# Performance work log

Hardware: AMD Instinct MI355X
Metric: run time of the kernel (lower is better)

The kernel has to match this reference:

```python
import jax
import jax.numpy as jnp
from jax import lax
import numpy as np

D_MODEL = 1024
BATCH = 2
SEQ = 16384
DEPTH = 4

GRID_W = 64
CTX_LEN = 256
HEAD_DIM = 64
SCALE = HEAD_DIM ** -0.5
ROPE_HALF = HEAD_DIM // 2
ROPE_FREQS = HEAD_DIM // 4
ROPE_THETA = 10000.0
Q_BLOCK = 128
A_HEADS = 8
A_KV_HEADS = 2
B_HEADS = 8
B_KV_HEADS = 2
WINDOW = 128
C_HEADS = 8
NA_ROWS = 8
NA_COLS = 16
D_HEADS = 8
DECAY_LORA = 64
ICLR_LORA = 64
GATE_LORA = 128
GN_EPS = 64e-5
RMS_EPS = 1e-6
NEG_INF = -1e30
FFN_HIDDEN = -(-8 * D_MODEL // (3 * 256)) * 256

A_Q = A_HEADS * HEAD_DIM
A_KV = A_KV_HEADS * HEAD_DIM
B_Q = B_HEADS * HEAD_DIM
B_KV = B_KV_HEADS * HEAD_DIM
C_W = C_HEADS * HEAD_DIM
D_W = D_HEADS * HEAD_DIM
EVEN_WIDTHS = (A_Q, A_KV, A_KV, B_Q, B_KV, B_KV)
EVEN_IN = A_Q + 2 * A_KV + B_Q + 2 * B_KV
EVEN_MIX = A_Q + B_Q
D_SHIFT_W = 3 * D_W + DECAY_LORA + ICLR_LORA + GATE_LORA
ODD_IN = 3 * C_W + D_SHIFT_W
ODD_MIX = C_W + D_W
N_EVEN = (DEPTH + 1) // 2
N_ODD = DEPTH // 2


def _split(t, widths):
    return jnp.split(t, [int(o) for o in np.cumsum(widths)[:-1]], axis=-1)


def rms_norm(t, gain):
    tf = t.astype(jnp.float32)
    tf = tf * lax.rsqrt(jnp.mean(tf * tf, axis=-1, keepdims=True) + RMS_EPS)
    return (tf * gain.astype(jnp.float32)).astype(t.dtype)


def modulate(t, shift, scale):
    return t * (1 + scale) + shift


def heads(t, n):
    return t.reshape(t.shape[:-1] + (n, HEAD_DIM))


def group(q, n_kv):
    return q.reshape(q.shape[:2] + (n_kv, q.shape[2] // n_kv, HEAD_DIM))


def axial_rope_tables(n_tokens):
    t = jnp.arange(n_tokens, dtype=jnp.int32)
    row = (t // GRID_W).astype(jnp.float32)
    col = (t % GRID_W).astype(jnp.float32)
    inv = ROPE_THETA ** (-jnp.arange(ROPE_FREQS, dtype=jnp.float32) / ROPE_FREQS)
    ang = jnp.concatenate([row[:, None] * inv, col[:, None] * inv], axis=-1)
    return jnp.cos(ang), jnp.sin(ang)


def apply_rope(t, cos, sin):
    c = cos[None, :, None, :].astype(t.dtype)
    s = sin[None, :, None, :].astype(t.dtype)
    t1, t2 = t[..., :ROPE_HALF], t[..., ROPE_HALF:]
    return jnp.concatenate([t1 * c - t2 * s, t1 * s + t2 * c], axis=-1)


def _sink_column(sink, shape):
    col = sink.astype(jnp.float32).reshape(1, shape[1], shape[2], 1, 1)
    return jnp.broadcast_to(col, shape[:-1] + (1,))


def dense_attention(q, k, v, sink=None):
    B, L, HKV, G, _ = q.shape
    n = k.shape[1]
    s = jnp.einsum('bqkgd,bnkd->bkgqn', q, k, preferred_element_type=jnp.float32) * SCALE
    if sink is not None:
        s = jnp.concatenate([s, _sink_column(sink, s.shape)], axis=-1)
    p = jax.nn.softmax(s, axis=-1)[..., :n].astype(v.dtype)
    return jnp.einsum('bkgqn,bnkd->bqkgd', p, v).reshape(B, L, HKV * G * HEAD_DIM)


def global_attention(q, k, v, kc, vc):
    B, S, HKV, G, _ = q.shape
    nblk = S // Q_BLOCK
    keys = jnp.concatenate([k, kc], axis=1)
    vals = jnp.concatenate([v, vc], axis=1)
    qb = jnp.moveaxis(q.reshape(B, nblk, Q_BLOCK, HKV, G, HEAD_DIM), 1, 0)

    def block(qblk):
        s = jnp.einsum('bqkgd,bnkd->bkgqn', qblk, keys, preferred_element_type=jnp.float32) * SCALE
        p = jax.nn.softmax(s, axis=-1).astype(vals.dtype)
        return jnp.einsum('bkgqn,bnkd->bqkgd', p, vals)

    o = lax.map(block, qb)
    return jnp.moveaxis(o, 0, 1).reshape(B, S, HKV * G * HEAD_DIM)


def window_attention(q, k, v, kc, vc, sink):
    B, S, HKV, G, _ = q.shape
    nblk = S // Q_BLOCK
    span = Q_BLOCK + 2 * WINDOW
    n_ctx = kc.shape[1]
    pad = ((0, 0), (WINDOW, WINDOW), (0, 0), (0, 0))
    kp, vp = jnp.pad(k, pad), jnp.pad(v, pad)
    qb = jnp.moveaxis(q.reshape(B, nblk, Q_BLOCK, HKV, G, HEAD_DIM), 1, 0)
    qi = jnp.arange(Q_BLOCK)[:, None]
    kj = jnp.arange(span)[None, :]
    band = jnp.abs(kj - WINDOW - qi) <= WINDOW

    def block(args):
        qblk, start = args
        ks = lax.dynamic_slice_in_dim(kp, start, span, axis=1)
        vs = lax.dynamic_slice_in_dim(vp, start, span, axis=1)
        pos = start - WINDOW + kj
        valid = band & (pos >= 0) & (pos < S)
        s_loc = jnp.einsum('bqkgd,bnkd->bkgqn', qblk, ks, preferred_element_type=jnp.float32) * SCALE
        s_loc = jnp.where(valid, s_loc, NEG_INF)
        s_ctx = jnp.einsum('bqkgd,bnkd->bkgqn', qblk, kc, preferred_element_type=jnp.float32) * SCALE
        s = jnp.concatenate([s_loc, s_ctx, _sink_column(sink, s_loc.shape)], axis=-1)
        p = jax.nn.softmax(s, axis=-1).astype(v.dtype)
        return (jnp.einsum('bkgqn,bnkd->bqkgd', p[..., :span], vs)
                + jnp.einsum('bkgqn,bnkd->bqkgd', p[..., span:span + n_ctx], vc))

    o = lax.map(block, (qb, jnp.arange(nblk) * Q_BLOCK))
    return jnp.moveaxis(o, 0, 1).reshape(B, S, HKV * G * HEAD_DIM)


def neighborhood_attention(q, k, v, kc, vc, rpb):
    B, S, H, _ = q.shape
    rows = S // GRID_W
    kr = min(NA_ROWS, rows)
    n_loc = kr * NA_COLS
    qg = jnp.moveaxis(q.reshape(B, rows, GRID_W, H, HEAD_DIM), 1, 0)
    kg = k.reshape(B, rows, GRID_W, H, HEAD_DIM)
    vg = v.reshape(B, rows, GRID_W, H, HEAD_DIM)
    col = jnp.arange(GRID_W)
    col_idx = jnp.clip(col - NA_COLS // 2, 0, GRID_W - NA_COLS)[:, None] + jnp.arange(NA_COLS)[None, :]
    dcol = col_idx - col[:, None] + NA_COLS - 1
    row_start = jnp.clip(jnp.arange(rows) - kr // 2, 0, rows - kr)

    def block(args):
        q_row, r, rs = args
        ks = lax.dynamic_slice_in_dim(kg, rs, kr, axis=1)[:, :, col_idx]
        vs = lax.dynamic_slice_in_dim(vg, rs, kr, axis=1)[:, :, col_idx]
        drow = rs + jnp.arange(kr) - r + NA_ROWS - 1
        bias = rpb[:, drow[None, :, None], dcol[:, None, :]].astype(jnp.float32)
        s_loc = jnp.einsum('bchd,bicjhd->bhcij', q_row, ks, preferred_element_type=jnp.float32) * SCALE + bias
        s_ctx = jnp.einsum('bchd,bnhd->bhcn', q_row, kc, preferred_element_type=jnp.float32) * SCALE
        s = jnp.concatenate([s_loc.reshape(B, H, GRID_W, n_loc), s_ctx], axis=-1)
        p = jax.nn.softmax(s, axis=-1).astype(v.dtype)
        p_loc = p[..., :n_loc].reshape(B, H, GRID_W, kr, NA_COLS)
        return (jnp.einsum('bhcij,bicjhd->bchd', p_loc, vs)
                + jnp.einsum('bhcn,bnhd->bchd', p[..., n_loc:], vc))

    o = lax.map(block, (qg, jnp.arange(rows), row_start))
    return jnp.moveaxis(o, 0, 1).reshape(B, S, H * HEAD_DIM)


def centred_shift_mix(z, mu):
    zp = jnp.pad(z, ((0, 0), (1, 1), (0, 0)))
    return z + (0.5 * (zp[:, :-2] + zp[:, 2:]) - z) * mu


def rwkv7_inputs(zd, w0, w2, a0, a2, g2, k_k, k_a):
    r, k, v, wd, ad, gd = _split(zd, (D_W, D_W, D_W, DECAY_LORA, ICLR_LORA, GATE_LORA))
    g = jax.nn.sigmoid(gd) @ g2
    kk = heads(k * k_k, D_HEADS).astype(jnp.float32)
    kk = kk / jnp.maximum(jnp.sqrt(jnp.sum(kk * kk, axis=-1, keepdims=True)), 1e-12)
    decay, kd, av = [], [], []
    for d in range(2):
        w = -jax.nn.softplus(-(w0[d] + jnp.tanh(wd) @ w2[d])) - 0.5
        a = jax.nn.sigmoid(a0[d] + ad @ a2[d])
        decay.append(heads(jnp.exp(-jnp.exp(w.astype(jnp.float32))), D_HEADS))
        kd.append(heads(k * (1 + (a - 1) * k_a), D_HEADS))
        av.append(heads(a, D_HEADS))
    return {"r": heads(r, D_HEADS), "v": heads(v, D_HEADS), "kk": kk, "g": g,
            "decay": decay, "k": kd, "a": av}


def wkv7_scan(state0, p, d, reverse, emit):
    seq = [p["decay"][d], p["k"][d], p["v"], p["kk"], p["a"][d]] + ([p["r"]] if emit else [])
    xs = tuple(jnp.moveaxis(t.astype(jnp.float32), 1, 0) for t in seq)

    def step(S, inp):
        w_t, k_t, v_t, kk_t, a_t = inp[:5]
        sa = jnp.einsum('bhvk,bhk->bhv', S, kk_t)
        S = (S * w_t[:, :, None, :] - sa[..., None] * (kk_t * a_t)[:, :, None, :]
             + v_t[..., None] * k_t[:, :, None, :])
        return S, (jnp.einsum('bhvk,bhk->bhv', S, inp[5]) if emit else None)

    S, ys = lax.scan(step, state0, xs, reverse=reverse)
    return S, (jnp.moveaxis(ys, 0, 1) if emit else None)


def rwkv7_readout(y, p, r_k, ln_w, ln_b):
    B, L, H, N = y.shape
    mean = jnp.mean(y, axis=-1, keepdims=True)
    var = jnp.mean(jnp.square(y - mean), axis=-1, keepdims=True)
    yn = ((y - mean) * lax.rsqrt(var + GN_EPS)).reshape(B, L, H * N)
    yn = yn * ln_w.astype(jnp.float32) + ln_b.astype(jnp.float32)
    r = p["r"].astype(jnp.float32)
    ksum = (p["k"][0] + p["k"][1]).astype(jnp.float32)
    bonus = jnp.sum(r * ksum * r_k.astype(jnp.float32), axis=-1, keepdims=True) * p["v"].astype(jnp.float32)
    return (yn + bonus.reshape(B, L, H * N)) * p["g"].astype(jnp.float32)


def even_mixer(h, hc, w_in, w_out, q_gain, k_gain, sink, cos, sin, need_ctx):
    qa, ka, va, qb, kb, vb = _split(h @ w_in, EVEN_WIDTHS)
    qca, kca, vca, qcb, kcb, vcb = _split(hc @ w_in, EVEN_WIDTHS)
    qa = apply_rope(rms_norm(heads(qa, A_HEADS), q_gain), cos, sin)
    ka = apply_rope(rms_norm(heads(ka, A_KV_HEADS), k_gain), cos, sin)
    kca = rms_norm(heads(kca, A_KV_HEADS), k_gain)
    va, vca = heads(va, A_KV_HEADS), heads(vca, A_KV_HEADS)
    qb = apply_rope(heads(qb, B_HEADS), cos, sin)
    kb = apply_rope(heads(kb, B_KV_HEADS), cos, sin)
    kcb, vb, vcb = heads(kcb, B_KV_HEADS), heads(vb, B_KV_HEADS), heads(vcb, B_KV_HEADS)
    y_a = global_attention(group(qa, A_KV_HEADS), ka, va, kca, vca)
    y_b = window_attention(group(qb, B_KV_HEADS), kb, vb, kcb, vcb, sink)
    y = jnp.concatenate([y_a, y_b], axis=-1) @ w_out
    if not need_ctx:
        return y, None
    qca = rms_norm(heads(qca, A_HEADS), q_gain)
    yc_a = dense_attention(group(qca, A_KV_HEADS), kca, vca)
    yc_b = dense_attention(group(heads(qcb, B_HEADS), B_KV_HEADS), kcb, vcb, sink)
    return y, jnp.concatenate([yc_a, yc_b], axis=-1) @ w_out


def odd_mixer(h, hc, w_in, w_out, rpb, mu, w0, w2, a0, a2, g2, k_k, k_a, r_k, ln_w, ln_b, need_ctx):
    q, k, v, zd = _split(h @ w_in, (C_W, C_W, C_W, D_SHIFT_W))
    qc, kc, vc, zdc = _split(hc @ w_in, (C_W, C_W, C_W, D_SHIFT_W))
# ... rest of the reference not shown
```

## Files before the change

kernel.hip:

```cpp
#include <hip/hip_runtime.h>
#include <hip/hip_cooperative_groups.h>
#include <cstdio>
#include <cstdint>
namespace cg = cooperative_groups;

#define DEV __device__ __forceinline__
typedef unsigned short u16;
typedef short bf16x8 __attribute__((ext_vector_type(8)));
typedef float f32x4 __attribute__((ext_vector_type(4)));
typedef const __attribute__((address_space(4))) float* cfp;
typedef const __attribute__((address_space(4))) unsigned* cup;

constexpr int DM = 1024, NB = 2, SEQ = 16384, NCTX = 256, RPB = SEQ + NCTX, MROWS = NB * RPB;
constexpr int FFH = 2816, ZDW = 1792;
constexpr float LOG2E = 1.4426950408889634f;
constexpr int NTHR = 512, NWAVE = 8;
constexpr int LDS_BYTES = 132096;

constexpr size_t MiB = 1u << 20;
constexpr size_t OFF_MOD = 0;
constexpr size_t OFF_ROPE = 512 * 1024;
constexpr size_t OFF_XC = 1 * MiB;
constexpr size_t OFF_WB = 3 * MiB;
constexpr size_t OFF_AO = 29 * MiB;
// ... 747 lines not shown
    int qtok[4], qhead[4]; bf16x8 qf[4][2];
#pragma unroll
    for (int i = 0; i < 4; ++i) {
        qtok[i] = gqa ? blk * 16 + qi : blk * 64 + i * 16 + qi; qhead[i] = gqa ? hk * 4 + i : hk;
        const size_t m = rowb + (qctx ? SEQ : 0) + qtok[i];
        const u16* qp = QB + m * pitch + qcol + qhead[i] * 64 + quad * 8;
        qf[i][0] = *(const bf16x8*)qp; qf[i][1] = *(const bf16x8*)(qp + 32);
    }
    f32x4 o[4][4]; float mrun[4], lrun[4];
#pragma unroll
    for (int i = 0; i < 4; ++i) {
#pragma unroll
        for (int d = 0; d < 4; ++d) o[i][d] = (f32x4){0.f, 0.f, 0.f, 0.f};
        if (mode == 1) { mrun[i] = sinkp[qhead[i]] * LOG2E; lrun[i] = (quad == 0) ? 1.f : 0.f; } else { mrun[i] = -1e30f; lrun[i] = 0.f; }
    }
    const u16* Kb = QB + kcol + hk * 64; const u16* Vb = QB + vcol + hk * 64;
    int n_local, ustart, rs = 0;
    if (qctx) { n_local = 0; ustart = 0; }
    else if (mode == 0) { n_local = RPB / 32; ustart = 0; }
    else if (mode == 1) { n_local = 9; ustart = blk * 16 - 128; }
    else { rs = min(max(blk - 4, 0), 248); n_local = 16; ustart = rs * 64; }
    const int n_ctx = (mode == 0 && !qctx) ? 0 : 8;
    for (int tt = 0; tt < n_local + n_ctx; ++tt) {
        const bool loc = tt < n_local;
        const int u0 = loc ? ustart + 32 * tt : SEQ + 32 * (tt - n_local);
        const bool masked = loc && mode != 0;
        bf16x8 kf[2][2];
#pragma unroll
        for (int kt = 0; kt < 2; ++kt) {
            const int u = min(max(u0 + kt * 16 + qi, 0), RPB - 1);
            const u16* kp = Kb + (rowb + u) * pitch + quad * 8;
            kf[kt][0] = *(const bf16x8*)kp; kf[kt][1] = *(const bf16x8*)(kp + 32);
        }
#pragma unroll
        for (int c = 0; c < 4; ++c) {
            const int idx = c * 64 + lane, key = idx >> 3, dc = idx & 7;
            const int u = min(max(u0 + key, 0), RPB - 1);
            const uint4 v = *(const uint4*)(Vb + (rowb + u) * pitch + dc * 8);
            *(uint4*)(sV + key * 72 + dc * 8) = v;
        }
        bf16x8 vf[4];
#pragma unroll
        for (int dt = 0; dt < 4; ++dt)
#pragma unroll
            for (int jj = 0; jj < 8; ++jj) {
                const int key = (jj < 4) ? quad * 4 + jj : 16 + quad * 4 + (jj - 4);
                vf[dt][jj] = (short)sV[key * 72 + dt * 16 + qi];
            }
#pragma unroll
        for (int i = 0; i < 4; ++i) {
            f32x4 s0 = (f32x4){0.f, 0.f, 0.f, 0.f}, s1 = (f32x4){0.f, 0.f, 0.f, 0.f};
            s0 = __builtin_amdgcn_mfma_f32_16x16x32_bf16(kf[0][0], qf[i][0], s0, 0, 0, 0);
            s0 = __builtin_amdgcn_mfma_f32_16x16x32_bf16(kf[0][1], qf[i][1], s0, 0, 0, 0);
            s1 = __builtin_amdgcn_mfma_f32_16x16x32_bf16(kf[1][0], qf[i][0], s1, 0, 0, 0);
            s1 = __builtin_amdgcn_mfma_f32_16x16x32_bf16(kf[1][1], qf[i][1], s1, 0, 0, 0);
            float sc[8];
#pragma unroll
            for (int j = 0; j < 4; ++j) { sc[j] = s0[j] * SCL; sc[4 + j] = s1[j] * SCL; }
            if (masked) {
                const int t = qtok[i];
#pragma unroll
                for (int e = 0; e < 8; ++e) {
                    const int u = u0 + (e >> 2) * 16 + quad * 4 + (e & 3);
                    if (mode == 1) {
                        const int dd = t - u;
                        const bool ok = (u >= 0) && (u < SEQ) && (dd <= 128) && (dd >= -128);
                        if (!ok) sc[e] = -INFINITY;
                    } else {
                        const int c = t & 63, r = t >> 6, ur = u >> 6, uc = u & 63;
                        const int cst = min(max(c - 8, 0), 48);
                        const bool ok = (uc >= cst) && (uc < cst + 16);
                        const int dr = min(max(ur - r + 7, 0), 14), dcx = min(max(uc - c + 15, 0), 30);
                        const float bias = rpb[(qhead[i] * 15 + dr) * 31 + dcx];
                        sc[e] = ok ? sc[e] + bias * LOG2E : -INFINITY;
                    }
                }
            }
            float mx = fmaxf(fmaxf(fmaxf(sc[0], sc[1]), fmaxf(sc[2], sc[3])), fmaxf(fmaxf(sc[4], sc[5]), fmaxf(sc[6], sc[7])));
            mx = fmaxf(mx, __shfl_xor(mx, 16)); mx = fmaxf(mx, __shfl_xor(mx, 32));
            const float mn = fmaxf(mrun[i], mx);
            const float al = __builtin_amdgcn_exp2f(mrun[i] - mn);
            mrun[i] = mn;
            float pe[8], ps = 0.f;
#pragma unroll
            for (int e = 0; e < 8; ++e) { pe[e] = __builtin_amdgcn_exp2f(sc[e] - mn); ps += pe[e]; }
            lrun[i] = lrun[i] * al + ps;
            union { unsigned u[4]; bf16x8 v; } pf;
            pf.u[0] = pk2(pe[0], pe[1]); pf.u[1] = pk2(pe[2], pe[3]); pf.u[2] = pk2(pe[4], pe[5]); pf.u[3] = pk2(pe[6], pe[7]);
#pragma unroll
            for (int dt = 0; dt < 4; ++dt) {
                o[i][dt] = o[i][dt] * al;
                o[i][dt] = __builtin_amdgcn_mfma_f32_16x16x32_bf16(vf[dt], pf.v, o[i][dt], 0, 0, 0);
            }
        }
    }
#pragma unroll
    for (int i = 0; i < 4; ++i) {
        float l = lrun[i]; l += __shfl_xor(l, 16); l += __shfl_xor(l, 32);
        const float inv = 1.f / l;
        const size_t m = rowb + (qctx ? SEQ : 0) + qtok[i];
        u16* op = AO + m * DM + ocol + qhead[i] * 64 + quad * 4;
#pragma unroll
        for (int dt = 0; dt < 4; ++dt) {
            uint2 w; w.x = pk2(o[i][dt][0] * inv, o[i][dt][1] * inv); w.y = pk2(o[i][dt][2] * inv, o[i][dt][3] * inv);
            *(uint2*)(op + dt * 16) = w;
        }
    }
}

DEV void phase_attn_even(PPtr p, int li, char* lds) {
    {
        const attn_body::bf16* RAWb = (const attn_body::bf16*)(p->ws + OFF_RAW); attn_body::bf16* AOb = (attn_body::bf16*)(p->ws + OFF_AO);
        const int G = gridDim.x, bx = blockIdx.x;
        if (G == 256) {
            const int vcu = (bx & 7) * 32 + (bx >> 3); const int x = vcu >> 5, combo = x >> 1, sub = (x & 1) * 32 + (vcu & 31);
            for (int i = 0; i < 4; ++i) attn_body::attn_unit<8>(combo >> 1, (combo & 1) * 4 + i, sub, RAWb, RAWb + 512, RAWb + 640, AOb, lds);
        } else {
            for (int u = bx; u < 1024; u += G) attn_body::attn_unit<8>(u >> 9, (u >> 6) & 7, u & 63, RAWb, RAWb + 512, RAWb + 640, AOb, lds);
        }
    }
    const int wave = tidx() >> 6, gw = blockIdx.x * NWAVE + wave, ngw = gridDim.x * NWAVE;
    u16* sV = (u16*)lds + wave * (32 * 72);
    const u16* RAW = (const u16*)(p->ws + OFF_RAW); u16* AO = (u16*)(p->ws + OFF_AO);
    const float* sink = p->in[12] + li * 8;
    for (int t = gw; t < 4224; t += ngw) {
        if (t < 4096) attn_wave<1, false>(RAW, 1536, 768, 1280, 1408, AO, 512, t >> 11, (t >> 10) & 1, t & 1023, sink, nullptr, sV);
        else if (t < 4160) { const int u = t - 4096; attn_wave<0, true>(RAW, 1536, 0, 512, 640, AO, 0, u >> 5, (u >> 4) & 1, u & 15, nullptr, nullptr, sV); }
        else { const int u = t - 4160; attn_wave<1, true>(RAW, 1536, 768, 1280, 1408, AO, 512, u >> 5, (u >> 4) & 1, u & 15, sink, nullptr, sV); }
    }
}
DEV void phase_attn_odd(PPtr p, int li, char* lds) {
    const int wave = tidx() >> 6, gw = blockIdx.x * NWAVE + wave, ngw = gridDim.x * NWAVE;
    u16* sV = (u16*)lds + wave * (32 * 72);
    const u16* QKV = (const u16*)(p->ws + OFF_RAW); u16* AO = (u16*)(p->ws + OFF_AO);
    const float* rpb = p->in[15] + li * 8 * 15 * 31;
    for (int t = gw; t < 4160; t += ngw) {
        if (t < 4096) attn_wave<2, false>(QKV, 1536, 0, 512, 1024, AO, 0, t >> 11, (t >> 8) & 7, t & 255, nullptr, rpb, sV);
        else { const int u = t - 4096; attn_wave<2, true>(QKV, 1536, 0, 512, 1024, AO, 0, u >> 5, (u >> 2) & 7, u & 3, nullptr, rpb, sV); }
    }
}

DEV float shiftmix_at(const u16* ZDb, int pp, int ch, float mu) {
    const bool lat = pp < SEQ; const int lo = lat ? 0 : SEQ, hi = lat ? SEQ : RPB;
    const u16* zc = ZDb + (size_t)pp * ZDW + ch;
    const float z = bf2f(zc[0]);
    const float a = (pp - 1 >= lo) ? bf2f(zc[-ZDW]) : 0.f, c = (pp + 1 < hi) ? bf2f(zc[ZDW]) : 0.f;
    return z + (0.5f * (a + c) - z) * mu;
}
DEV void phase_rwkv_prep(PPtr p, int li, int bb) {
    const int tid = tidx(), lane = tid & 63, gw = blockIdx.x * NWAVE + (tid >> 6), ngw = gridDim.x * NWAVE;
    const u16* ZDb = (const u16*)(p->ws + OFF_ZD) + (size_t)bb * RPB * ZDW;
    const float* mu = p->in[16] + li * ZDW; const float* kkw = p->in[22] + li * 512;
    u16* R = (u16*)(p->ws + OFF_R); u16* KK = (u16*)(p->ws + OFF_KK); u16* V = (u16*)(p->ws + OFF_V); u16* LA = (u16*)(p->ws + OFF_LA);
    {
        u16* LB = (u16*)(p->ws + OFF_PU);
        const float* w2 = p->in[18] + (size_t)li * 2 * 64 * 512; const float* a2 = p->in[20] + (size_t)li * 2 * 64 * 512; const float* g2 = p->in[21] + (size_t)li * 128 * 512;
        for (int idx = gw * 64 + lane; idx < 2560 * 32; idx += ngw * 64) {
            const int n = idx >> 5, kc = (idx & 31) * 8, type = n >> 9, nn = n & 511;
            float f[8];
#pragma unroll
            for (int e = 0; e < 8; ++e) {
                const int k = kc + e; float x = 0.f;
                if (type < 2) { if (k < 64) x = w2[((size_t)type * 64 + k) * 512 + nn]; }
                else if (type < 4) { if (k >= 64 && k < 128) x = a2[((size_t)(type - 2) * 64 + (k - 64)) * 512 + nn]; }
                else { if (k >= 128) x = g2[(size_t)(k - 128) * 512 + nn]; }
                f[e] = x;
            }
            *(uint4*)(LB + (size_t)n * 256 + kc) = pack8(f);
        }
    }
    {
        float4* Yz = (float4*)(p->ws + OFF_Y0); const float4 z = {0.f, 0.f, 0.f, 0.f};
        for (size_t i = (size_t)gw * 64 + lane; i < (size_t)RPB * 512 / 4; i += (size_t)ngw * 64) Yz[i] = z;
    }
    for (int pp = gw; pp < RPB; pp += ngw) {
        const bool lat = pp < SEQ; const int lo = lat ? 0 : SEQ, hi = lat ? SEQ : RPB;
        const bool hp = pp - 1 >= lo, hn = pp + 1 < hi;
        const u16* zc = ZDb + (size_t)pp * ZDW;
#pragma unroll
        for (int j = 0; j < 4; ++j) {
            const int c8 = lane + 64 * j;
            if (j == 3 && lane >= 32) break;
            const int ch = 8 * c8;
            float z[8], a[8], c[8], zs[8];
            unpack8(*(const uint4*)(zc + ch), z);
            if (hp) unpack8(*(const uint4*)(zc - ZDW + ch), a); else { for (int e = 0; e < 8; ++e) a[e] = 0.f; }
            if (hn) unpack8(*(const uint4*)(zc + ZDW + ch), c); else { for (int e = 0; e < 8; ++e) c[e] = 0.f; }
            const float4 m0 = *(const float4*)(mu + ch), m1 = *(const float4*)(mu + ch + 4);
            const float mm[8] = {m0.x, m0.y, m0.z, m0.w, m1.x, m1.y, m1.z, m1.w};
#pragma unroll
            for (int e = 0; e < 8; ++e) zs[e] = z[e] + (0.5f * (a[e] + c[e]) - z[e]) * mm[e];
            if (j == 0) *(uint4*)(R + (size_t)pp * 512 + ch) = pack8(zs);
            else if (j == 1) {
                const float4 k0 = *(const float4*)(kkw + ch - 512), k1 = *(const float4*)(kkw + ch - 512 + 4);
                const float kw[8] = {k0.x, k0.y, k0.z, k0.w, k1.x, k1.y, k1.z, k1.w};
                float t[8], ss = 0.f;
#pragma unroll
                for (int e = 0; e < 8; ++e) { t[e] = zs[e] * kw[e]; ss += t[e] * t[e]; }
                ss += __shfl_xor(ss, 1); ss += __shfl_xor(ss, 2); ss += __shfl_xor(ss, 4);
                const float inv = 1.f / fmaxf(sqrtf(ss), 1e-12f);
#pragma unroll
                for (int e = 0; e < 8; ++e) t[e] *= inv;
                *(uint4*)(KK + (size_t)pp * 512 + ch - 512) = pack8(t);
            } else if (j == 2) *(uint4*)(V + (size_t)pp * 512 + ch - 1024) = pack8(zs);
            else {
                float o[8];
#pragma unroll
                for (int e = 0; e < 8; ++e) o[e] = (lane < 8) ? tanhf(zs[e]) : (lane < 16) ? zs[e] : sigmoidf_(zs[e]);
                *(uint4*)(LA + (size_t)pp * 256 + ch - 1536) = pack8(o);
            }
        }
    }
}
struct EpiDecay { float* DEC; const float* w0; int d;
    DEV void operator()(int r, int c, float v, float) const {
        const float x = -(w0[c] + v); const float sp = x > 20.f ? x : log1pf(expf(x)); const float w = -sp - 0.5f;
        DEC[((size_t)r * 2 + d) * 512 + c] = expf(-expf(w)); } };
struct EpiIclr { u16* KD; u16* BQ; const u16* KK; const u16* ZDb; const float* a0; const float* ka; const float* muk; int d;
    DEV void operator()(int r, int c, float v, float) const {
        const float a = sigmoidf_(a0[c] + v);
        const float k = shiftmix_at(ZDb, r, 512 + c, muk[c]);
        KD[((size_t)r * 2 + d) * 512 + c] = (u16)f2bf(k * (1.f + (a - 1.f) * ka[c]));
        BQ[((size_t)r * 2 + d) * 512 + c] = (u16)f2bf(bf2f(KK[(size_t)r * 512 + c]) * a); } };
struct EpiGate { u16* G; DEV void operator()(int r, int c, float v, float) const { G[(size_t)r * 512 + c] = (u16)f2bf(v); } };

DEV int pos_to_pp(int s, int d) { return (s < NCTX) ? (d ? SEQ + NCTX - 1 - s : SEQ + s) : (d ? SEQ - 1 - (s - NCTX) : s - NCTX); }
struct StepV { float d; unsigned a; unsigned b; float v; };
DEV StepV load_step(const float* DEC, const u16* KD, const u16* BQ, const u16* KK, const u16* R, const u16* V, int pp, int h, int d, int lane) {
    const size_t e1 = (size_t)pp * 512 + h * 64, e2 = ((size_t)pp * 2 + d) * 512 + h * 64;
    StepV s;
    s.d = DEC[e2 + lane];
    s.a = (lane < 32) ? ((const unsigned*)(KD + e2))[lane] : ((const unsigned*)(BQ + e2))[lane - 32];
    s.b = (lane < 32) ? ((const unsigned*)(KK + e1))[lane] : ((const unsigned*)(R + e1))[lane - 32];
    s.v = bf2f(V[e1 + lane]);
    return s;
}
typedef float f32x2 __attribute__((ext_vector_type(2)));
constexpr int SSLOT = 320;
typedef __attribute__((address_space(3))) float* ldsf;
typedef const __attribute__((address_space(3))) f32x4* lds4;
DEV void stage_step(ldsf slot, const StepV& s, int lane) {
    slot[lane] = s.d;
    *(__attribute__((address_space(3))) f32x2*)(slot + 64 + 2 * lane) = (f32x2){bflo(s.a), bfhi(s.a)};
    *(__attribute__((address_space(3))) f32x2*)(slot + 192 + 2 * lane) = (f32x2){bflo(s.b), bfhi(s.b)};
}
#define LO2(v) ((f32x2){(v)[0], (v)[1]})
#define HI2(v) ((f32x2){(v)[2], (v)[3]})
template <int MODE>
DEV float scan_step(f32x2 (&S)[32], ldsf sl, float vv) {
    lds4 D = (lds4)sl;
    f32x2 sa = {0.f, 0.f}, sb = {0.f, 0.f};
#pragma unroll
    for (int q = 0; q < 16; ++q) { const f32x4 k4 = D[48 + q]; sa += S[2 * q] * LO2(k4); sb += S[2 * q + 1] * HI2(k4);
        if ((q & 3) == 3) asm volatile("" : "+v"(D), "+v"(sa), "+v"(sb)); }
    const float nsa = -((sa[0] + sa[1]) + (sb[0] + sb[1]));
    const f32x2 nsa2 = {nsa, nsa}, vv2 = {vv, vv};
    f32x2 y = {0.f, 0.f}, z = {0.f, 0.f};
#pragma unroll
    for (int q = 0; q < 16; ++q) {
        const f32x4 d4 = D[q], b4 = D[32 + q];
        f32x2 t0 = nsa2 * LO2(b4), t1 = nsa2 * HI2(b4);
        if (MODE >= 1) { const f32x4 kd4 = D[16 + q]; t0 += vv2 * LO2(kd4); t1 += vv2 * HI2(kd4); }
        S[2 * q] = S[2 * q] * LO2(d4) + t0; S[2 * q + 1] = S[2 * q + 1] * HI2(d4) + t1;
        if (MODE == 2) { const f32x4 r4 = D[64 + q]; y += S[2 * q] * LO2(r4); z += S[2 * q + 1] * HI2(r4); }
        else y += S[2 * q + 1];
        if ((q & 1) == 1) asm volatile("" : "+v"(D), "+v"(y), "+v"(z), "+v"(S[2 * q + 1]));
    }
    return (y[0] + y[1]) + (z[0] + z[1]);
}
template <int WHICH>
DEV void scan1_pass(PPtr p, char* lds) {
    const int tid = tidx(), lane = tid & 63, wv = __builtin_amdgcn_readfirstlane(tid >> 6), gw = blockIdx.x * NWAVE + wv, ngw = gridDim.x * NWAVE;
    const float* DEC = (const float*)(p->ws + OFF_DEC); const u16* KD = (const u16*)(p->ws + OFF_KD); const u16* BQ = (const u16*)(p->ws + OFF_BQ);
    const u16* KK = (const u16*)(p->ws + OFF_KK); const u16* R = (const u16*)(p->ws + OFF_R); const u16* V = (const u16*)(p->ws + OFF_V);
    float* PU = (float*)(p->ws + OFF_PU);
    ldsf ring = (ldsf)lds + wv * (3 * SSLOT);
    for (int task = gw; task < 16 * NCH; task += ngw) {
        const int seq = task >> 7, c = task & 127, h = seq >> 1, d = seq & 1;
#define LD(st) load_step(DEC, KD, BQ, KK, R, V, pos_to_pp(c * CLEN + min((st), CLEN - 1), d), h, d, lane)
        f32x2 X[32];
        int ln = lane; asm volatile("" : "+v"(ln));
#pragma unroll
        for (int j = 0; j < 32; ++j) X[j] = (f32x2){(WHICH == 0 && 2 * j == ln) ? 1.f : 0.f, (WHICH == 0 && 2 * j + 1 == ln) ? 1.f : 0.f};
        float vvA, vvB;
        { const StepV s0 = LD(0), s1 = LD(1); stage_step(ring, s0, lane); stage_step(ring + SSLOT, s1, lane); vvA = s0.v; vvB = s1.v; }
        StepV g0 = LD(2), g1 = LD(3), g2 = LD(4), g3 = LD(5);
        int cs = 0, ns = 2;
        float chain = 0.f;
#pragma unroll 1
        for (int st = 0; st < CLEN; ++st) {
            chain += scan_step<2>(X, ring + cs * SSLOT, WHICH ? vvA : 0.f);
            stage_step(ring + ns * SSLOT, g0, lane);
            vvA = vvB; vvB = g0.v; g0 = g1; g1 = g2; g2 = g3; g3 = LD(st + 6);
            cs = (cs == 2) ? 0 : cs + 1; ns = (ns == 2) ? 0 : ns + 1;
        }
#undef LD
        float4* o = (float4*)(PU + ((size_t)task * 2 + WHICH) * 4096 + lane * 64);
#pragma unroll
        for (int j = 0; j < 16; ++j) o[j] = (float4){X[2 * j][0], X[2 * j][1], X[2 * j + 1][0], X[2 * j + 1][1]};
        if (chain == 1.2345e38f) o[0] = (float4){chain, chain, chain, chain};
    }
}
DEV void phase_scan1(PPtr p, char* lds) { scan1_pass<0>(p, lds); scan1_pass<1>(p, lds); }
DEV void phase_scan2(PPtr p, char* lds) {
    if (blockIdx.x >= 16) return;
    const int tid = tidx(), lane = tid & 63, w = __builtin_amdgcn_readfirstlane(tid >> 6), seq = blockIdx.x;
    float* sS = (float*)lds;
    float* sP = sS + 2 * 64 * 68;
    float* PU = (float*)(p->ws + OFF_PU) + (size_t)seq * NCH * 2 * 4096;
    const int rt = w >> 1, ct0 = (w & 1) * 2, r = lane & 15, q = lane >> 4;
    for (int i = tid; i < 64 * 68; i += NTHR) sS[i] = 0.f;
    const int prow = tid >> 3, pcol = (tid & 7) * 8;
#define PLOAD(c_, lo, hi) do { const float4* s_ = (const float4*)(PU + (size_t)(c_) * 8192 + prow * 64 + pcol); lo = s_[0]; hi = s_[1]; } while (0)
#define ULOAD(c_, u_) do { const float* s_ = PU + (size_t)(c_) * 8192 + 4096; _Pragma("unroll") for (int t = 0; t < 2; ++t) _Pragma("unroll") for (int j = 0; j < 4; ++j) u_[t][j] = s_[(16 * rt + 4 * q + j) * 64 + 16 * (ct0 + t) + r]; } while (0)
    float4 pa0, pa1, pb0, pb1;
    { float4 t0, t1; PLOAD(0, t0, t1); *(float4*)(sP + prow * 68 + pcol) = t0; *(float4*)(sP + prow * 68 + pcol + 4) = t1; }
    PLOAD(1, pa0, pa1); PLOAD(2, pb0, pb1);
    float ua[2][4], ub[2][4], mine[2][4];
    ULOAD(0, ua); ULOAD(1, ub);
#pragma unroll
    for (int t = 0; t < 2; ++t)
#pragma unroll
        for (int j = 0; j < 4; ++j) mine[t][j] = 0.f;
    __syncthreads();
    for (int c = 0; c < NCH; ++c) {
        const int cur = c & 1;
        float* Um = PU + (size_t)c * 8192 + 4096;
#pragma unroll
        for (int t = 0; t < 2; ++t)
#pragma unroll
            for (int j = 0; j < 4; ++j) Um[(16 * rt + 4 * q + j) * 64 + 16 * (ct0 + t) + r] = mine[t][j];
        f32x4 a0 = {ua[0][0], ua[0][1], ua[0][2], ua[0][3]}, a1 = {ua[1][0], ua[1][1], ua[1][2], ua[1][3]};
        const float* Sc = sS + cur * (64 * 68); const float* Pc = sP + cur * (64 * 68);
#pragma unroll
        for (int ks = 0; ks < 16; ++ks) {
            const float av = Sc[(16 * rt + r) * 68 + 4 * ks + q];
            const float b0 = Pc[(4 * ks + q) * 68 + 16 * ct0 + r], b1 = Pc[(4 * ks + q) * 68 + 16 * ct0 + 16 + r];
            a0 = __builtin_amdgcn_mfma_f32_16x16x4f32(av, b0, a0, 0, 0, 0);
            a1 = __builtin_amdgcn_mfma_f32_16x16x4f32(av, b1, a1, 0, 0, 0);
        }
        float* Sn = sS + (cur ^ 1) * (64 * 68);
#pragma unroll
        for (int j = 0; j < 4; ++j) { Sn[(16 * rt + 4 * q + j) * 68 + 16 * ct0 + r] = a0[j]; Sn[(16 * rt + 4 * q + j) * 68 + 16 * ct0 + 16 + r] = a1[j]; mine[0][j] = a0[j]; mine[1][j] = a1[j]; }
        { float* Pn = sP + (cur ^ 1) * (64 * 68); *(float4*)(Pn + prow * 68 + pcol) = pa0; *(float4*)(Pn + prow * 68 + pcol + 4) = pa1; }
        pa0 = pb0; pa1 = pb1;
        { const int c3 = min(c + 3, NCH - 1); PLOAD(c3, pb0, pb1); }
#pragma unroll
        for (int t = 0; t < 2; ++t)
#pragma unroll
            for (int j = 0; j < 4; ++j) ua[t][j] = ub[t][j];
        { const int c2 = c + 2; if (c2 < NCH) ULOAD(c2, ub); }
        __syncthreads();
    }
#undef PLOAD
#undef ULOAD
}
DEV void phase_scan3(PPtr p, char* lds) {
    const int tid = tidx(), lane = tid & 63, wv = __builtin_amdgcn_readfirstlane(tid >> 6), gw = blockIdx.x * NWAVE + wv, ngw = gridDim.x * NWAVE;
    const float* DEC = (const float*)(p->ws + OFF_DEC); const u16* KD = (const u16*)(p->ws + OFF_KD); const u16* BQ = (const u16*)(p->ws + OFF_BQ);
    const u16* KK = (const u16*)(p->ws + OFF_KK); const u16* R = (const u16*)(p->ws + OFF_R); const u16* V = (const u16*)(p->ws + OFF_V);
    const float* PU = (const float*)(p->ws + OFF_PU);
    float* Y = (float*)(p->ws + OFF_Y0);
    ldsf ring = (ldsf)lds + wv * (3 * SSLOT);
    for (int task = gw; task < 16 * NCH; task += ngw) {
        const int seq = task >> 7, c = task & 127, h = seq >> 1, d = seq & 1;
        f32x2 S[32];
        {
            const float4* si = (const float4*)(PU + ((size_t)task * 2 + 1) * 4096 + lane * 64);
#pragma unroll
            for (int j = 0; j < 16; ++j) { const float4 t = si[j]; S[2 * j] = (f32x2){t.x, t.y}; S[2 * j + 1] = (f32x2){t.z, t.w}; }
        }
#define LD(st) load_step(DEC, KD, BQ, KK, R, V, pos_to_pp(c * CLEN + min((st), CLEN - 1), d), h, d, lane)
#define YADD(st, y) unsafeAtomicAdd(Y + (size_t)pos_to_pp(c * CLEN + (st), d) * 512 + h * 64 + lane, (y))
        float vvA, vvB;
        { const StepV s0 = LD(0), s1 = LD(1); stage_step(ring, s0, lane); stage_step(ring + SSLOT, s1, lane); vvA = s0.v; vvB = s1.v; }
        StepV g0 = LD(2), g1 = LD(3), g2 = LD(4), g3 = LD(5);
        int cs = 0, ns = 2;
#pragma unroll 1
        for (int st = 0; st < CLEN; ++st) {
            const float y = scan_step<2>(S, ring + cs * SSLOT, vvA); YADD(st, y);
            stage_step(ring + ns * SSLOT, g0, lane);
            vvA = vvB; vvB = g0.v; g0 = g1; g1 = g2; g2 = g3; g3 = LD(st + 6);
            cs = (cs == 2) ? 0 : cs + 1; ns = (ns == 2) ? 0 : ns + 1;
        }
#undef LD
#undef YADD
    }
}
DEV void phase_readout(PPtr p, int li, int bb) {
    const int tid = tidx(), lane = tid & 63, gw = blockIdx.x * NWAVE + (tid >> 6), ngw = gridDim.x * NWAVE;
    const float* Y0 = (const float*)(p->ws + OFF_Y0);
    const u16* KD = (const u16*)(p->ws + OFF_KD); const u16* R = (const u16*)(p->ws + OFF_R); const u16* V = (const u16*)(p->ws + OFF_V); const u16* G = (const u16*)(p->ws + OFF_G);
    const float* rk = p->in[24] + li * 512; const float* lnw = p->in[25] + li * 512; const float* lnb = p->in[26] + li * 512;
    u16* AO = (u16*)(p->ws + OFF_AO);
    const int c = 8 * lane;
    float rkv[8], lw[8], lb[8];
    { const float4 a = *(const float4*)(rk + c), b = *(const float4*)(rk + c + 4); rkv[0] = a.x; rkv[1] = a.y; rkv[2] = a.z; rkv[3] = a.w; rkv[4] = b.x; rkv[5] = b.y; rkv[6] = b.z; rkv[7] = b.w; }
    { const float4 a = *(const float4*)(lnw + c), b = *(const float4*)(lnw + c + 4); lw[0] = a.x; lw[1] = a.y; lw[2] = a.z; lw[3] = a.w; lw[4] = b.x; lw[5] = b.y; lw[6] = b.z; lw[7] = b.w; }
    { const float4 a = *(const float4*)(lnb + c), b = *(const float4*)(lnb + c + 4); lb[0] = a.x; lb[1] = a.y; lb[2] = a.z; lb[3] = a.w; lb[4] = b.x; lb[5] = b.y; lb[6] = b.z; lb[7] = b.w; }
    for (int pp = gw; pp < RPB; pp += ngw) {
        const size_t m = (size_t)bb * RPB + pp, e = (size_t)pp * 512 + c;
        const float4 ya = *(const float4*)(Y0 + e), yb = *(const float4*)(Y0 + e + 4);
        const float y[8] = {ya.x, ya.y, ya.z, ya.w, yb.x, yb.y, yb.z, yb.w};
        float r[8], k0[8], k1[8], v[8], g[8];
        unpack8(*(const uint4*)(R + e), r); unpack8(*(const uint4*)(KD + ((size_t)pp * 2) * 512 + c), k0); unpack8(*(const uint4*)(KD + ((size_t)pp * 2 + 1) * 512 + c), k1);
        unpack8(*(const uint4*)(V + e), v); unpack8(*(const uint4*)(G + e), g);
        float sm = 0.f, bs = 0.f;
#pragma unroll
        for (int j = 0; j < 8; ++j) { sm += y[j]; bs += r[j] * (k0[j] + k1[j]) * rkv[j]; }
        sm += __shfl_xor(sm, 1); sm += __shfl_xor(sm, 2); sm += __shfl_xor(sm, 4);
        bs += __shfl_xor(bs, 1); bs += __shfl_xor(bs, 2); bs += __shfl_xor(bs, 4);
        const float mean = sm * (1.f / 64.f);
        float vs = 0.f;
#pragma unroll
        for (int j = 0; j < 8; ++j) { const float dv = y[j] - mean; vs += dv * dv; }
        vs += __shfl_xor(vs, 1); vs += __shfl_xor(vs, 2); vs += __shfl_xor(vs, 4);
        const float rstd = rsqrtf(vs * (1.f / 64.f) + 64e-5f);
        float o[8];
#pragma unroll
        for (int j = 0; j < 8; ++j) o[j] = ((y[j] - mean) * rstd * lw[j] + lb[j] + bs * v[j]) * g[j];
        *(uint4*)(AO + m * DM + 512 + c) = pack8(o);
    }
}
DEV void phase_final(PPtr p) {
    const int lane = tidx() & 63, gw = blockIdx.x * NWAVE + (tidx() >> 6), ngw = gridDim.x * NWAVE;
    const float* gain = p->in[29];
    for (int m = gw; m < NB * SEQ; m += ngw) {
        float4* xr = (float4*)(p->out + (size_t)m * DM);
        float4 v[4]; float ss = 0.f;
#pragma unroll
        for (int j = 0; j < 4; ++j) { v[j] = xr[lane + 64 * j]; ss += v[j].x * v[j].x + v[j].y * v[j].y + v[j].z * v[j].z + v[j].w * v[j].w; }
        ss = wave_sum(ss);
        const float rstd = rsqrtf(ss * (1.f / DM) + 1e-6f);
#pragma unroll
        for (int j = 0; j < 4; ++j) {
            const float4 g = *(const float4*)(gain + (lane + 64 * j) * 4);
            float4 o; o.x = v[j].x * rstd * g.x; o.y = v[j].y * rstd * g.y; o.z = v[j].z * rstd * g.z; o.w = v[j].w * rstd * g.w;
            xr[lane + 64 * j] = o;
        }
    }
}

constexpr size_t OFF_BAR = 768 * 1024;
DEV void gbar(PPtr kp_, unsigned& nbar) {
    asm volatile("s_waitcnt vmcnt(0)" ::: "memory");
    __syncthreads();
    if (threadIdx.x == 0) {
        unsigned* ctr = (unsigned*)(kp_->ws + OFF_BAR);
        __builtin_amdgcn_fence(__ATOMIC_RELEASE, "agent");
        asm volatile("s_waitcnt vmcnt(0)" ::: "memory");
        ++nbar;
        __hip_atomic_fetch_add(ctr, 1u, __ATOMIC_RELAXED, __HIP_MEMORY_SCOPE_AGENT);
        const unsigned target = nbar * gridDim.x;
        while (__hip_atomic_load(ctr, __ATOMIC_RELAXED, __HIP_MEMORY_SCOPE_AGENT) < target) __builtin_amdgcn_s_sleep(1);
        __builtin_amdgcn_fence(__ATOMIC_ACQUIRE, "agent");
        asm volatile("s_waitcnt vmcnt(0)" ::: "memory");
    }
    __syncthreads();
}
#define p launder(kp)
#define SYNC() gbar(launder(kp), nbar)
template <int bb>
DEV void do_rwkv_batch(PPtr kp, unsigned& nbar, char* lds, int li) {
    unsigned char* ws = launder(kp)->ws;
    u16* ZD = (u16*)(ws + OFF_ZD);
                phase_rwkv_prep(p, li, bb); SYNC();
                const u16* LA = (const u16*)(ws + OFF_LA); const u16* ZDb = ZD + (size_t)bb * RPB * ZDW;
                { pg8::EpiLoraT e{(float*)(ws + OFF_DEC), (u16*)(ws + OFF_KD), (u16*)(ws + OFF_BQ), (u16*)(ws + OFF_G), (const u16*)(ws + OFF_KK), ZDb,
                                  p->in[17] + (size_t)li * 1024, p->in[19] + (size_t)li * 1024, p->in[23] + li * 512, p->in[16] + li * ZDW + 512};
                  int kl_ = 256; asm volatile("" : "+s"(kl_));
                  pg8::Gemm g_{(const pg8::bf16_t*)LA, (const pg8::bf16_t*)(ws + OFF_PU), RPB, 2560, kl_}; pg8::StaticOrder S_; S_.init(RPB, 2560, (int)gridDim.x, (int)blockIdx.x);
                  pg8::gemm_phase<pg8::EpiLoraT, pg8::StaticOrder, true, true>((PG8_LAS unsigned char*)lds, g_, S_, e); }
                SYNC();
                phase_scan1(p, lds); SYNC();
                phase_scan2(p, lds); SYNC();
                phase_scan3(p, lds); SYNC();
                phase_readout(p, li, bb); SYNC();
            }
template <int layer>
DEV void do_layer(PPtr kp, unsigned& nbar, char* lds) {
    unsigned char* ws = launder(kp)->ws;
    const float* mod = (const float*)(ws + OFF_MOD);
    u16* HN = (u16*)(ws + OFF_HN); u16* AO = (u16*)(ws + OFF_AO); u16* RAW = (u16*)(ws + OFF_RAW); u16* ZD = (u16*)(ws + OFF_ZD);
        const int li = layer >> 1;
        const float* lmod = mod + (size_t)layer * 3 * 6144;
        phase_wprep(p, layer, lds); phase_normmod(p, layer, 0); SYNC();
        const pg8::bf16_t* WB = (const pg8::bf16_t*)(ws + OFF_WB);
#define GEMM8(A_, B_, N_, K_, E_) do { pg8::Gemm g_{(const pg8::bf16_t*)(A_), (B_), MROWS, (N_), (K_)}; pg8::StaticOrder S_; S_.init(MROWS, (N_), (int)gridDim.x, (int)blockIdx.x); \
            pg8::gemm_phase<decltype(E_), pg8::StaticOrder, true, true>((PG8_LAS unsigned char*)lds, g_, S_, E_); } while (0)
        if (!(layer & 1)) {
            { pg8::EpiStoreT e{RAW, 1536, 1 << 30, RAW, 1536}; GEMM8(HN, WB + WB_IN, 1536, DM, e); } SYNC();
            phase_even_post(p, li); SYNC();
            phase_attn_even(p, li, lds); SYNC();
            { pg8::EpiResidT e{p, lmod + 2048}; GEMM8(AO, WB + WB_OUT, DM, DM, e); } SYNC();
        } else {
            { pg8::EpiStoreT e{RAW, 1536, 1536, ZD, ZDW}; GEMM8(HN, WB + WB_IN, 3328, DM, e); } SYNC();
            phase_attn_odd(p, li, lds); SYNC();
            do_rwkv_batch<0>(kp, nbar, lds, li);
            do_rwkv_batch<1>(kp, nbar, lds, li);
            { pg8::EpiResidT e{p, lmod + 2048}; GEMM8(AO, WB + WB_OUT, DM, DM, e); } SYNC();
        }
        phase_normmod(p, layer, 1); SYNC();
        { pg8::EpiSwigluT e{RAW}; GEMM8(HN, WB + WB_F1, 5632, DM, e); } SYNC();
        { pg8::EpiResidT e{p, lmod + 5120}; GEMM8(RAW, WB + WB_F2, DM, FFH, e); } SYNC();
    }
__global__ void __launch_bounds__(NTHR) mega(Params p_unused) {
    PPtr kp = (PPtr)__builtin_amdgcn_kernarg_segment_ptr();
    extern __shared__ __attribute__((aligned(16))) char lds[];
    cg::grid_group grid = cg::this_grid();
    unsigned nbar = 0;
    grid.sync();
    phase_init(p, lds); SYNC();
    do_layer<0>(kp, nbar, lds);
    do_layer<1>(kp, nbar, lds);
    do_layer<2>(kp, nbar, lds);
    do_layer<3>(kp, nbar, lds);
    phase_final(p);
}
#undef p
#undef SYNC

extern "C" void kernel_launch(void* const* d_in, const int* in_sizes, int n_in, void* d_out, int out_size, void* d_ws, size_t ws_size, hipStream_t stream) {
    static int grid = 0;
    if (grid == 0) {
        if (n_in != 30 || ws_size < WS_NEED || out_size != NB * SEQ * DM) { fprintf(stderr, "kernel_launch: unexpected problem shape (n_in %d ws %zu out %d)\n", n_in, ws_size, out_size); grid = -1; return; }
        int dev = 0, cus = 0, per_cu = 0;
        hipGetDevice(&dev);
        hipDeviceGetAttribute(&cus, hipDeviceAttributeMultiprocessorCount, dev);
        hipFuncSetAttribute((const void*)mega, hipFuncAttributeMaxDynamicSharedMemorySize, LDS_BYTES);
        hipOccupancyMaxActiveBlocksPerMultiprocessor(&per_cu, (const void*)mega, NTHR, LDS_BYTES);
        if (per_cu < 1) per_cu = 1;
        if (per_cu > 1) per_cu = 1;
        grid = cus * per_cu;
    }
    if (grid < 0) return;
    Params p{};
    for (int i = 0; i < 30; ++i) p.in[i] = (const float*)d_in[i];
    p.out = (float*)d_out; p.ws = (unsigned char*)d_ws;
    hipMemsetAsync((char*)d_ws + OFF_BAR, 0, 256, stream);
    void* args[] = {&p};
    hipError_t e = hipLaunchCooperativeKernel((const void*)mega, dim3(grid), dim3(NTHR), args, LDS_BYTES, stream);
    if (e != hipSuccess) fprintf(stderr, "cooperative launch failed: %s (grid %d)\n", hipGetErrorString(e), grid);
}
```

Baseline: 12.90 ms.

## Parallelize RWKV chunk-state scan across 8 segment groups per sequence

The sequential inter-chunk state scan ran on only 16 blocks, one per sequence, each walking all 128 chunks. It is now split into two phases over 128 blocks. Phase 2a computes each 16-chunk segment's local prefix products and sums, plus segment totals. Phase 2b replays the preceding segment totals and then the local chunks to produce the correct carried states. This cuts the serial depth, but adds an extra grid barrier, doubles the MFMA work in 2a, adds redundant chain steps in 2b, and reuses the OFF_LA buffer as scratch.

After: 12.22 ms. 1.06x faster.

```diff
diff --git a/kernel.hip b/kernel.hip
--- a/kernel.hip
+++ b/kernel.hip
@@ -1073,36 +1073,75 @@
     }
 }
 DEV void phase_scan1(PPtr p, char* lds) { scan1_pass<0>(p, lds); scan1_pass<1>(p, lds); }
-DEV void phase_scan2(PPtr p, char* lds) {
-    if (blockIdx.x >= 16) return;
-    const int tid = tidx(), lane = tid & 63, w = __builtin_amdgcn_readfirstlane(tid >> 6), seq = blockIdx.x;
-    float* sS = (float*)lds;
-    float* sP = sS + 2 * 64 * 68;
-    float* PU = (float*)(p->ws + OFF_PU) + (size_t)seq * NCH * 2 * 4096;
+#define S2_PLOAD(ent_, lo, hi) do { const float4* s_ = (const float4*)((ent_) + prow * 64 + pcol); lo = s_[0]; hi = s_[1]; } while (0)
+#define S2_ULOAD(ent_, u_) do { const float* s_ = (ent_) + 4096; _Pragma("unroll") for (int t_ = 0; t_ < 2; ++t_) _Pragma("unroll") for (int j_ = 0; j_ < 4; ++j_) u_[t_][j_] = s_[(16 * rt + 4 * q + j_) * 64 + 16 * (ct0 + t_) + r]; } while (0)
+#define S2_CSTORE(dst_, a0_, a1_) do { float* d_ = (dst_); _Pragma("unroll") for (int j_ = 0; j_ < 4; ++j_) { d_[(16 * rt + 4 * q + j_) * 64 + 16 * ct0 + r] = a0_[j_]; d_[(16 * rt + 4 * q + j_) * 64 + 16 * ct0 + 16 + r] = a1_[j_]; } } while (0)
+#define S2_LSTORE(dst_, a0_, a1_) do { float* d_ = (dst_); _Pragma("unroll") for (int j_ = 0; j_ < 4; ++j_) { d_[(16 * rt + 4 * q + j_) * 68 + 16 * ct0 + r] = a0_[j_]; d_[(16 * rt + 4 * q + j_) * 68 + 16 * ct0 + 16 + r] = a1_[j_]; } } while (0)
+DEV void phase_scan2a(PPtr p, char* lds) {
+    if (blockIdx.x >= 128) return;
+    const int tid = tidx(), lane = tid & 63, w = __builtin_amdgcn_readfirstlane(tid >> 6), seq = blockIdx.x >> 3, g = blockIdx.x & 7;
+    float* sX = (float*)lds; float* sZ = sX + 2 * 64 * 68; float* sP = sZ + 2 * 64 * 68;
+    float* PUg = (float*)(p->ws + OFF_PU) + (size_t)(seq * NCH + 16 * g) * 8192;
+    float* TOT = (float*)(p->ws + OFF_LA) + (size_t)(seq * 8 + g) * 8192;
     const int rt = w >> 1, ct0 = (w & 1) * 2, r = lane & 15, q = lane >> 4;
+    const int prow = tid >> 3, pcol = (tid & 7) * 8;
+    for (int i = tid; i < 64 * 68; i += NTHR) { const int row = i / 68, col = i - row * 68; sX[i] = (row == col) ? 1.f : 0.f; sZ[i] = 0.f; }
+    float4 pa0, pa1, pb0, pb1;
+    { float4 t0, t1; S2_PLOAD(PUg, t0, t1); *(float4*)(sP + prow * 68 + pcol) = t0; *(float4*)(sP + prow * 68 + pcol + 4) = t1; }
+    S2_PLOAD(PUg + 8192, pa0, pa1); S2_PLOAD(PUg + 2 * 8192, pb0, pb1);
+    float ua[2][4], ub[2][4];
+    S2_ULOAD(PUg, ua); S2_ULOAD(PUg + 8192, ub);
+    __syncthreads();
+    for (int jj = 0; jj < 16; ++jj) {
+        const int cur = jj & 1;
+        f32x4 x0 = {0.f, 0.f, 0.f, 0.f}, x1 = {0.f, 0.f, 0.f, 0.f};
+        f32x4 z0 = {ua[0][0], ua[0][1], ua[0][2], ua[0][3]}, z1 = {ua[1][0], ua[1][1], ua[1][2], ua[1][3]};
+        const float* Xc = sX + cur * (64 * 68); const float* Zc = sZ + cur * (64 * 68); const float* Pc = sP + cur * (64 * 68);
+#pragma unroll
+        for (int ks = 0; ks < 16; ++ks) {
+            const float ax = Xc[(16 * rt + r) * 68 + 4 * ks + q], az = Zc[(16 * rt + r) * 68 + 4 * ks + q];
+            const float b0 = Pc[(4 * ks + q) * 68 + 16 * ct0 + r], b1 = Pc[(4 * ks + q) * 68 + 16 * ct0 + 16 + r];
+            x0 = __builtin_amdgcn_mfma_f32_16x16x4f32(ax, b0, x0, 0, 0, 0); x1 = __builtin_amdgcn_mfma_f32_16x16x4f32(ax, b1, x1, 0, 0, 0);
+            z0 = __builtin_amdgcn_mfma_f32_16x16x4f32(az, b0, z0, 0, 0, 0); z1 = __builtin_amdgcn_mfma_f32_16x16x4f32(az, b1, z1, 0, 0, 0);
+        }
+        S2_LSTORE(sX + (cur ^ 1) * (64 * 68), x0, x1); S2_LSTORE(sZ + (cur ^ 1) * (64 * 68), z0, z1);
+        S2_CSTORE(PUg + (size_t)jj * 8192, x0, x1); S2_CSTORE(PUg + (size_t)jj * 8192 + 4096, z0, z1);
+        if (jj == 15) { S2_CSTORE(TOT, x0, x1); S2_CSTORE(TOT + 4096, z0, z1); }
+        { float* Pn = sP + (cur ^ 1) * (64 * 68); *(float4*)(Pn + prow * 68 + pcol) = pa0; *(float4*)(Pn + prow * 68 + pcol + 4) = pa1; }
+        pa0 = pb0; pa1 = pb1;
+        S2_PLOAD(PUg + (size_t)min(jj + 3, 15) * 8192, pb0, pb1);
+#pragma unroll
+        for (int t = 0; t < 2; ++t)
+#pragma unroll
+            for (int j = 0; j < 4; ++j) ua[t][j] = ub[t][j];
+        if (jj + 2 < 16) S2_ULOAD(PUg + (size_t)(jj + 2) * 8192, ub);
+        __syncthreads();
+    }
+}
+DEV void phase_scan2b(PPtr p, char* lds) {
+    if (blockIdx.x >= 128) return;
+    const int tid = tidx(), lane = tid & 63, w = __builtin_amdgcn_readfirstlane(tid >> 6), seq = blockIdx.x >> 3, g = blockIdx.x & 7;
+    float* sS = (float*)lds; float* sP = sS + 2 * 64 * 68;
+    float* PUg = (float*)(p->ws + OFF_PU) + (size_t)(seq * NCH + 16 * g) * 8192;
+    float* TOTs = (float*)(p->ws + OFF_LA) + (size_t)(seq * 8) * 8192;
+    const int rt = w >> 1, ct0 = (w & 1) * 2, r = lane & 15, q = lane >> 4;
+    const int prow = tid >> 3, pcol = (tid & 7) * 8;
+    const int T = g + 16;
+#define S2_ENT(t_) ((min((t_), T - 1) < g) ? TOTs + (size_t)min((t_), T - 1) * 8192 : PUg + (size_t)(min((t_), T - 1) - g) * 8192)
     for (int i = tid; i < 64 * 68; i += NTHR) sS[i] = 0.f;
-    const int prow = tid >> 3, pcol = (tid & 7) * 8;
-#define PLOAD(c_, lo, hi) do { const float4* s_ = (const float4*)(PU + (size_t)(c_) * 8192 + prow * 64 + pcol); lo = s_[0]; hi = s_[1]; } while (0)
-#define ULOAD(c_, u_) do { const float* s_ = PU + (size_t)(c_) * 8192 + 4096; _Pragma("unroll") for (int t = 0; t < 2; ++t) _Pragma("unroll") for (int j = 0; j < 4; ++j) u_[t][j] = s_[(16 * rt + 4 * q + j) * 64 + 16 * (ct0 + t) + r]; } while (0)
     float4 pa0, pa1, pb0, pb1;
-    { float4 t0, t1; PLOAD(0, t0, t1); *(float4*)(sP + prow * 68 + pcol) = t0; *(float4*)(sP + prow * 68 + pcol + 4) = t1; }
-    PLOAD(1, pa0, pa1); PLOAD(2, pb0, pb1);
-    float ua[2][4], ub[2][4], mine[2][4];
-    ULOAD(0, ua); ULOAD(1, ub);
-#pragma unroll
-    for (int t = 0; t < 2; ++t)
-#pragma unroll
-        for (int j = 0; j < 4; ++j) mine[t][j] = 0.f;
+    { float4 t0, t1; S2_PLOAD(S2_ENT(0), t0, t1); *(float4*)(sP + prow * 68 + pcol) = t0; *(float4*)(sP + prow * 68 + pcol + 4) = t1; }
+    S2_PLOAD(S2_ENT(1), pa0, pa1); S2_PLOAD(S2_ENT(2), pb0, pb1);
+    float ua[2][4], ub[2][4];
+    S2_ULOAD(S2_ENT(0), ua); S2_ULOAD(S2_ENT(1), ub);
+    f32x4 m0 = {0.f, 0.f, 0.f, 0.f}, m1 = {0.f, 0.f, 0.f, 0.f};
+    int sb = 0;
     __syncthreads();
-    for (int c = 0; c < NCH; ++c) {
-        const int cur = c & 1;
-        float* Um = PU + (size_t)c * 8192 + 4096;
-#pragma unroll
-        for (int t = 0; t < 2; ++t)
-#pragma unroll
-            for (int j = 0; j < 4; ++j) Um[(16 * rt + 4 * q + j) * 64 + 16 * (ct0 + t) + r] = mine[t][j];
+    for (int t = 0; t < T; ++t) {
+        const int cur = t & 1; const bool chain = t < g;
+        if (!chain) S2_CSTORE(PUg + (size_t)(t - g) * 8192 + 4096, m0, m1);
         f32x4 a0 = {ua[0][0], ua[0][1], ua[0][2], ua[0][3]}, a1 = {ua[1][0], ua[1][1], ua[1][2], ua[1][3]};
-        const float* Sc = sS + cur * (64 * 68); const float* Pc = sP + cur * (64 * 68);
+        const float* Sc = sS + sb * (64 * 68); const float* Pc = sP + cur * (64 * 68);
 #pragma unroll
         for (int ks = 0; ks < 16; ++ks) {
             const float av = Sc[(16 * rt + r) * 68 + 4 * ks + q];
@@ -1110,21 +1149,19 @@
             a0 = __builtin_amdgcn_mfma_f32_16x16x4f32(av, b0, a0, 0, 0, 0);
             a1 = __builtin_amdgcn_mfma_f32_16x16x4f32(av, b1, a1, 0, 0, 0);
         }
-        float* Sn = sS + (cur ^ 1) * (64 * 68);
-#pragma unroll
-        for (int j = 0; j < 4; ++j) { Sn[(16 * rt + 4 * q + j) * 68 + 16 * ct0 + r] = a0[j]; Sn[(16 * rt + 4 * q + j) * 68 + 16 * ct0 + 16 + r] = a1[j]; mine[0][j] = a0[j]; mine[1][j] = a1[j]; }
+        m0 = a0; m1 = a1;
+        if (chain) { S2_LSTORE(sS + (sb ^ 1) * (64 * 68), a0, a1); sb ^= 1; }
         { float* Pn = sP + (cur ^ 1) * (64 * 68); *(float4*)(Pn + prow * 68 + pcol) = pa0; *(float4*)(Pn + prow * 68 + pcol + 4) = pa1; }
         pa0 = pb0; pa1 = pb1;
-        { const int c3 = min(c + 3, NCH - 1); PLOAD(c3, pb0, pb1); }
-#pragma unroll
-        for (int t = 0; t < 2; ++t)
-#pragma unroll
-            for (int j = 0; j < 4; ++j) ua[t][j] = ub[t][j];
-        { const int c2 = c + 2; if (c2 < NCH) ULOAD(c2, ub); }
+        S2_PLOAD(S2_ENT(t + 3), pb0, pb1);
+#pragma unroll
+        for (int u = 0; u < 2; ++u)
+#pragma unroll
+            for (int j = 0; j < 4; ++j) ua[u][j] = ub[u][j];
+        if (t + 2 < T) S2_ULOAD(S2_ENT(t + 2), ub);
         __syncthreads();
     }
-#undef PLOAD
-#undef ULOAD
+#undef S2_ENT
 }
 DEV void phase_scan3(PPtr p, char* lds) {
     const int tid = tidx(), lane = tid & 63, wv = __builtin_amdgcn_readfirstlane(tid >> 6), gw = blockIdx.x * NWAVE + wv, ngw = gridDim.x * NWAVE;
@@ -1244,7 +1281,8 @@
                   pg8::gemm_phase<pg8::EpiLoraT, pg8::StaticOrder, true, true>((PG8_LAS unsigned char*)lds, g_, S_, e); }
                 SYNC();
                 phase_scan1(p, lds); SYNC();
-                phase_scan2(p, lds); SYNC();
+                phase_scan2a(p, lds); SYNC();
+                phase_scan2b(p, lds); SYNC();
                 phase_scan3(p, lds); SYNC();
                 phase_readout(p, li, bb); SYNC();
             }
```
